# Kernel tuning notes

Hardware: AMD Instinct MI355X
Metric: run time of the kernel (lower is better)

The kernel has to match this reference:

```python
import math
import jax
import jax.numpy as jnp
from jax import lax
import numpy as np

D_MODEL = 1024
BATCH = 16
SEQ = 4096
DEPTH = 4

HEAD_DIM = 64
GRID_W = 64
EPS = 1e-6
NEG_INF = -1e30

NA_HEADS = 4
NA_KH_MAX = 8
NA_KW = 16

DIL_HEADS = 8
DIL_PATTERNS = ((128, 1), (512, 4), (2048, 16))
DIL_BLK = 128

MLA_HEADS = 4
MLA_Q_LORA = 384
MLA_KV_LORA = 256
MLA_NOPE = 64
MLA_ROPE = 32
MLA_V = 64
MLA_BLK = 128
ROPE_THETA = 10000.0

T5_BUCKETS = 32
T5_MAX_DIST = 1024

D_FF = 2816
CONV_W = 3

D_A = NA_HEADS * HEAD_DIM
D_B = DIL_HEADS * HEAD_DIM
D_C = MLA_HEADS * MLA_V
D_MIX = D_A + D_B + D_C
D_IN = 3 * D_A + 3 * D_B + MLA_Q_LORA + MLA_KV_LORA + MLA_ROPE
N_MOD = 6


def rms_norm(x, g):
    xf = x.astype(jnp.float32)
    y = xf * lax.rsqrt(jnp.mean(xf * xf, axis=-1, keepdims=True) + EPS)
    return (y * g.astype(jnp.float32)).astype(x.dtype)


def rope_tables(seq_len):
    inv_freq = jnp.asarray(ROPE_THETA ** (-np.arange(0, MLA_ROPE, 2, dtype=np.float32) / MLA_ROPE), jnp.float32)
    ang = jnp.arange(seq_len, dtype=jnp.float32)[:, None] * inv_freq[None, :]
    return jnp.cos(ang), jnp.sin(ang)


def apply_rope(x, cos, sin):
    half = x.shape[-1] // 2
    x1, x2 = x[..., :half], x[..., half:]
    c = cos[None, :, None, :].astype(x.dtype)
    s = sin[None, :, None, :].astype(x.dtype)
    return jnp.concatenate([x1 * c - x2 * s, x1 * s + x2 * c], axis=-1)


def neighbourhood_attention(q, k, v, rpb):
    B, S, H, Dh = q.shape
    rows = S // GRID_W
    kh = min(NA_KH_MAX, rows)
    qg = q.reshape(B, rows, GRID_W, H, Dh)
    kg = k.reshape(B, rows, GRID_W, H, Dh)
    vg = v.reshape(B, rows, GRID_W, H, Dh)
    col = np.arange(GRID_W)
    c_start = np.clip(col - NA_KW // 2, 0, GRID_W - NA_KW)
    c_idx = c_start[:, None] + np.arange(NA_KW)[None, :]
    d_col = c_idx - col[:, None] + (NA_KW - 1)
    row = np.arange(rows)
    r_start = np.clip(row - kh // 2, 0, rows - kh)
    d_row = r_start[:, None] + np.arange(kh)[None, :] - row[:, None] + (NA_KH_MAX - 1)
    scale = Dh ** -0.5

    def one_row(args):
        r, r0, dr = args
        q_r = lax.dynamic_index_in_dim(qg, r, axis=1, keepdims=False)
        k_r = lax.dynamic_slice_in_dim(kg, r0, kh, axis=1)[:, :, c_idx]
        v_r = lax.dynamic_slice_in_dim(vg, r0, kh, axis=1)[:, :, c_idx]
        bias = rpb[:, dr[:, None, None], d_col[None, :, :]]
        s = jnp.einsum("bwhd,biwjhd->bhwij", q_r, k_r).astype(jnp.float32) * scale
        s = s + jnp.transpose(bias, (0, 2, 1, 3)).astype(jnp.float32)[None]
        p = jax.nn.softmax(s.reshape(B, H, GRID_W, kh * NA_KW), axis=-1)
        p = p.reshape(B, H, GRID_W, kh, NA_KW).astype(v.dtype)
        return jnp.einsum("bhwij,biwjhd->bwhd", p, v_r)

    out = lax.map(one_row, (jnp.arange(rows, dtype=jnp.int32),
                            jnp.asarray(r_start, jnp.int32),
                            jnp.asarray(d_row, jnp.int32)))
    return jnp.transpose(out, (1, 0, 2, 3, 4)).reshape(B, S, H, Dh)


def t5_bucket(rel):
    nb = T5_BUCKETS // 2
    max_exact = nb // 2
    n = np.abs(rel)
    large = max_exact + (np.log(np.maximum(n, 1) / max_exact)
                         / math.log(T5_MAX_DIST / max_exact) * (nb - max_exact)).astype(np.int64)
    large = np.minimum(large, nb - 1)
    return (np.where(rel > 0, nb, 0) + np.where(n < max_exact, n, large)).astype(np.int32)


def dilated_branch(q, k, v, t5_table, window, dilation):
    B, S, H, Dh = q.shape
    d = dilation
    half = window // (2 * d)
    L = S // d
    nblk = -(-L // DIL_BLK)
    Lp = nblk * DIL_BLK
    kb_len = DIL_BLK + 2 * half

    def residue_major(t):
        return jnp.transpose(t.reshape(B, L, d, H, Dh), (0, 2, 1, 3, 4))

    qr = jnp.pad(residue_major(q), ((0, 0), (0, 0), (0, Lp - L), (0, 0), (0, 0)))
    qr = qr.reshape(B, d, nblk, DIL_BLK, H, Dh)
    kv_pad = ((0, 0), (0, 0), (half, Lp - L + half), (0, 0), (0, 0))
    k_idx = np.arange(nblk)[:, None] * DIL_BLK + np.arange(kb_len)[None, :]
    kr = jnp.take(jnp.pad(residue_major(k), kv_pad), k_idx, axis=2)
    vr = jnp.take(jnp.pad(residue_major(v), kv_pad), k_idx, axis=2)

    a = np.arange(DIL_BLK)[:, None]
    j = np.arange(kb_len)[None, :]
    rel_m = j - half - a
    m_key = np.arange(nblk)[:, None, None] * DIL_BLK + (j - half)[None]
    valid = (np.abs(rel_m) <= half)[None] & (m_key >= 0) & (m_key < L)
    bias = jnp.transpose(t5_table[t5_bucket(rel_m * d)], (2, 0, 1)).astype(jnp.float32)

    s = jnp.einsum("brnqhd,brnkhd->brnhqk", qr, kr).astype(jnp.float32) * (Dh ** -0.5)
    s = jnp.where(valid[None, None, :, None], s + bias, NEG_INF)
    lse = jax.nn.logsumexp(s, axis=-1)
    p = jnp.exp(s - lse[..., None]).astype(v.dtype)
    o = jnp.einsum("brnhqk,brnkhd->brnqhd", p, vr)
    o = o.reshape(B, d, Lp, H, Dh)[:, :, :L]
    o = jnp.transpose(o, (0, 2, 1, 3, 4)).reshape(B, S, H, Dh)
    lse = jnp.transpose(lse, (0, 1, 2, 4, 3)).reshape(B, d, Lp, H)[:, :, :L]
    lse = jnp.transpose(lse, (0, 2, 1, 3)).reshape(B, S, H)
    return o, lse


def dilated_attention(q, k, v, t5_table):
    outs, lses = [], []
    for window, dilation in DIL_PATTERNS:
        o, lse = dilated_branch(q, k, v, t5_table, window, dilation)
        outs.append(o)
        lses.append(lse)
    w = jax.nn.softmax(jnp.stack(lses, axis=0), axis=0)
    mixed = jnp.sum(w[..., None] * jnp.stack(outs, axis=0).astype(jnp.float32), axis=0)
    return mixed.astype(q.dtype)


def latent_attention(c_q, c_kv, k_rope_raw, g_q, g_kv, w_uq, w_ukv, cos, sin):
    B, S, _ = c_q.shape
    q = (rms_norm(c_q, g_q) @ w_uq).reshape(B, S, MLA_HEADS, MLA_NOPE + MLA_ROPE)
    q_nope, q_rope = q[..., :MLA_NOPE], apply_rope(q[..., MLA_NOPE:], cos, sin)
    kv = (rms_norm(c_kv, g_kv) @ w_ukv).reshape(B, S, MLA_HEADS, MLA_NOPE + MLA_V)
    k_nope, v = kv[..., :MLA_NOPE], kv[..., MLA_NOPE:]
    k_rope = apply_rope(k_rope_raw[:, :, None, :], cos, sin)[:, :, 0]
    nb = S // MLA_BLK
    scale = (MLA_NOPE + MLA_ROPE) ** -0.5

    def to_blocks(t):
        return jnp.moveaxis(t.reshape(B, nb, MLA_BLK, MLA_HEADS, t.shape[-1]), 1, 0)

    def one_block(args):
        qn, qr = args
        s = jnp.einsum("bqhd,bkhd->bhqk", qn, k_nope) + jnp.einsum("bqhd,bkd->bhqk", qr, k_rope)
        p = jax.nn.softmax(s.astype(jnp.float32) * scale, axis=-1).astype(v.dtype)
        return jnp.einsum("bhqk,bkhd->bqhd", p, v)

    o = lax.map(one_block, (to_blocks(q_nope), to_blocks(q_rope)))
    return jnp.moveaxis(o, 0, 1).reshape(B, S, MLA_HEADS * MLA_V)


def hybrid_mixer(h, w_in, rpb, t5_table, g_q, g_kv, w_uq, w_ukv, w_out, cos, sin):
    B, S, _ = h.shape
    z = h @ w_in
    bounds = [int(b) for b in np.cumsum([D_A, D_A, D_A, D_B, D_B, D_B, MLA_Q_LORA, MLA_KV_LORA])]
    q_a, k_a, v_a, q_b, k_b, v_b, c_q, c_kv, k_rope_raw = jnp.split(z, bounds, axis=-1)

    def heads(t, n):
        return t.reshape(B, S, n, HEAD_DIM)

    o_a = neighbourhood_attention(heads(q_a, NA_HEADS), heads(k_a, NA_HEADS),
                                  heads(v_a, NA_HEADS), rpb).reshape(B, S, D_A)
    o_b = dilated_attention(heads(q_b, DIL_HEADS), heads(k_b, DIL_HEADS),
                            heads(v_b, DIL_HEADS), t5_table).reshape(B, S, D_B)
    o_c = latent_attention(c_q, c_kv, k_rope_raw, g_q, g_kv, w_uq, w_ukv, cos, sin)
    return jnp.concatenate([o_a, o_b, o_c], axis=-1) @ w_out


def conv_ffn(h, w_up, conv_w, conv_b, w_down):
    S = h.shape[1]
    a, g = jnp.split(h @ w_up, 2, axis=-1)
    pad = CONV_W // 2
    gp = jnp.pad(g, ((0, 0), (pad, pad), (0, 0)))
    gc = conv_b
    for i in range(CONV_W):
        gc = gc + gp[:, i:i + S] * conv_w[i]
    return (jax.nn.gelu(gc) * a) @ w_down


def setup_inputs(seed: int = 0) -> dict:
    key = jax.random.key(seed)
    ks = jax.random.split(key, 20)

    def nrm(k, shape, s):
        return jax.random.normal(k, shape, jnp.float32) * s

    def gain(k, shape):
        return 1.0 + 0.05 * jax.random.normal(k, shape, jnp.float32)

    return {
        "x": nrm(ks[0], (BATCH, SEQ, D_MODEL), 1.0),
        "c": nrm(ks[1], (BATCH, D_MODEL), 1.0),
        "w_ada": nrm(ks[2], (DEPTH, D_MODEL, N_MOD * D_MODEL), 0.5 * D_MODEL ** -0.5),
        "b_ada": nrm(ks[3], (DEPTH, N_MOD * D_MODEL), 0.02),
        "g_pre_mix": gain(ks[4], (DEPTH, D_MODEL)),
        "g_post_mix": gain(ks[5], (DEPTH, D_MODEL)),
        "g_pre_ffn": gain(ks[6], (DEPTH, D_MODEL)),
        "g_post_ffn": gain(ks[7], (DEPTH, D_MODEL)),
        "w_in": nrm(ks[8], (DEPTH, D_MODEL, D_IN), D_MODEL ** -0.5),
        "na_rpb": nrm(ks[9], (DEPTH, NA_HEADS, 2 * NA_KH_MAX - 1, 2 * NA_KW - 1), 0.1),
        "t5_table": nrm(ks[10], (T5_BUCKETS, DIL_HEADS), 0.1),
        "mla_g_q": gain(ks[11], (DEPTH, MLA_Q_LORA)),
        "mla_g_kv": gain(ks[12], (DEPTH, MLA_KV_LORA)),
        "w_uq": nrm(ks[13], (DEPTH, MLA_Q_LORA, MLA_HEADS * (MLA_NOPE + MLA_ROPE)), MLA_Q_LORA ** -0.5),
        "w_ukv": nrm(ks[14], (DEPTH, MLA_KV_LORA, MLA_HEADS * (MLA_NOPE + MLA_V)), MLA_KV_LORA ** -0.5),
        "w_out": nrm(ks[15], (DEPTH, D_MIX, D_MODEL), D_MIX ** -0.5),
        "w_up": nrm(ks[16], (DEPTH, D_MODEL, 2 * D_FF), D_MODEL ** -0.5),
        "conv_w": nrm(ks[17], (DEPTH, CONV_W, D_FF), CONV_W ** -0.5),
        "conv_b": nrm(ks[18], (DEPTH, D_FF), 0.02),
        "w_down": nrm(ks[19], (DEPTH, D_FF, D_MODEL), D_FF ** -0.5),
    }


def reference(x, c, w_ada, b_ada, g_pre_mix, g_post_mix, g_pre_ffn, g_post_ffn, w_in, na_rpb,
              t5_table, mla_g_q, mla_g_kv, w_uq, w_ukv, w_out, w_up, conv_w, conv_b, w_down):
    S = x.shape[1]
    cos, sin = rope_tables(S)
    c_act = jax.nn.silu(c)
    for l in range(DEPTH):
        mod = c_act @ w_ada[l] + b_ada[l]
        sh1, sc1, g1, sh2, sc2, g2 = [m[:, None, :] for m in jnp.split(mod, N_MOD, axis=-1)]
        h = rms_norm(x, g_pre_mix[l]) * (1.0 + sc1) + sh1
        y = hybrid_mixer(h, w_in[l], na_rpb[l], t5_table, mla_g_q[l], mla_g_kv[l],
                         w_uq[l], w_ukv[l], w_out[l], cos, sin)
        x = x + g1 * rms_norm(y, g_post_mix[l])
        h = rms_norm(x, g_pre_ffn[l]) * (1.0 + sc2) + sh2
        y = conv_ffn(h, w_up[l], conv_w[l], conv_b[l], w_down[l])
        x = x + g2 * rms_norm(y, g_post_ffn[l])
    return x
```

## Files before the change

kernel.hip:

```cpp
#include <hip/hip_runtime.h>
#include <hip/hip_cooperative_groups.h>
#include <cstdint>
#include <cstdio>
namespace cg = cooperative_groups;

#define LAS __attribute__((address_space(3)))
typedef unsigned short bf16_t;
typedef short bf16x8 __attribute__((ext_vector_type(8)));
typedef short s16x4 __attribute__((ext_vector_type(4)));
typedef float f32x4 __attribute__((ext_vector_type(4)));
typedef float f32x2 __attribute__((ext_vector_type(2)));
typedef unsigned u32x4 __attribute__((ext_vector_type(4)));
typedef unsigned u32x2 __attribute__((ext_vector_type(2)));
typedef __bf16 bf16x2_t __attribute__((ext_vector_type(2)));

constexpr int DM = 1024, NB = 16, SEQ = 4096, MTOK = NB * SEQ, DEPTH = 4;
constexpr int DIN = 2976, ZLD = 3072, DFF = 2816;
constexpr int ZC_QA = 0, ZC_KA = 256, ZC_VA = 512, ZC_QB = 768, ZC_KB = 1280, ZC_VB = 1792, ZC_CQ = 2304, ZC_CKV = 2688, ZC_KR = 2944;
constexpr float EPS = 1e-6f, LOG2E = 1.4426950408889634f;
constexpr int NTHR = 512, NWAVE = 8;
constexpr int S64 = 160, S96 = 224;

constexpr size_t MiB = 1u << 20;
constexpr size_t WS_MOD = 0;
// ... 74 lines not shown
        __builtin_amdgcn_global_load_lds((const unsigned*)((const char*)(gbase) + (voff)[_i]), (LAS unsigned*)(lds + (bufoff) + ldsw + _i * 8192), 16, 0, 0); } while (0)
#define PG8_LDA(dst, b, h) do { _Pragma("unroll") for (int m = 0; m < 4; ++m) _Pragma("unroll") for (int k = 0; k < 2; ++k) dst[m][k] = *(const LAS bf16x8*)(lds + PG8_SA(b, h) + aoff + m * 2048 + k * 1024); } while (0)
#define PG8_LDB(dst, b, h) do { _Pragma("unroll") for (int n = 0; n < 2; ++n) _Pragma("unroll") for (int k = 0; k < 2; ++k) dst[n][k] = *(const LAS bf16x8*)(lds + PG8_SB(b, h) + boff + n * 2048 + k * 1024); } while (0)
#define PG8_MMA(ai, bj, At, Bt) do { __builtin_amdgcn_s_setprio(1); _Pragma("unroll") for (int m = 0; m < 4; ++m) _Pragma("unroll") for (int n = 0; n < 2; ++n) _Pragma("unroll") for (int k = 0; k < 2; ++k) \
        acc[ai][bj][m][n] = __builtin_amdgcn_mfma_f32_16x16x32_bf16(Bt[n][k], At[m][k], acc[ai][bj][m][n], 0, 0, 0); __builtin_amdgcn_s_setprio(0); } while (0)
#define PG8_WAIT_V(n) asm volatile("s_waitcnt vmcnt(" #n ")" ::: "memory")
#define PG8_WAIT_L(n) asm volatile("s_waitcnt lgkmcnt(" #n ")" ::: "memory")
#define PG8_BAR __builtin_amdgcn_s_barrier()
#define PG8_SCHED __builtin_amdgcn_sched_barrier(0)
    Unit cur, nxt; int ui = 0;
    if (!S.next(0, cur)) return;
    f32x4 acc[2][2][4][2];
#pragma unroll
    for (int a = 0; a < 2; ++a)
#pragma unroll
        for (int b = 0; b < 2; ++b)
#pragma unroll
            for (int m = 0; m < 4; ++m)
#pragma unroll
                for (int n = 0; n < 2; ++n) acc[a][b][m][n] = (f32x4){0.f, 0.f, 0.f, 0.f};
    bf16x8 At[4][2], B0[2][2], B1[2][2];
    const char* cA = (const char*)g.A + (size_t)cur.pm * tstepA; const char* cB = (const char*)g.Bt + (size_t)cur.pn * tstepB;
    PG8_STAGE(PG8_SB(0, 0), cB, voffB); PG8_STAGE(PG8_SB(0, 1), cB + hstepB, voffB); PG8_STAGE(PG8_SA(0, 0), cA, voffA); PG8_STAGE(PG8_SA(0, 1), cA + hstepA, voffA);
    if (wr == 1) PG8_BAR;
    PG8_WAIT_V(2); PG8_BAR;
    PG8_STAGE(PG8_SB(1, 0), cB + kstep, voffB); PG8_STAGE(PG8_SA(1, 0), cA + kstep, voffA); PG8_STAGE(PG8_SB(1, 1), cB + hstepB + kstep, voffB);
    PG8_WAIT_V(6); PG8_BAR;
    for (;;) {
        const bool has_next = S.next(ui + 1, nxt);
        const char* nA = has_next ? (const char*)g.A + (size_t)nxt.pm * tstepA : cA; const char* nB = has_next ? (const char*)g.Bt + (size_t)nxt.pn * tstepB : cB;
        for (int t = 0; t < nt; t += 2) {
            const bool last = (t == nt - 2);
            const char* a1 = cA + (size_t)(t + 1) * kstep;
            const char* a2 = last ? nA : cA + (size_t)(t + 2) * kstep; const char* b2 = last ? nB : cB + (size_t)(t + 2) * kstep;
            const char* a3 = a2 + kstep; const char* b3 = b2 + kstep;
            PG8_LDB(B0, 0, 0); PG8_LDB(B1, 0, 1); PG8_SCHED; PG8_LDA(At, 0, 0); PG8_STAGE(PG8_SA(1, 1), a1 + hstepA, voffA);
            PG8_WAIT_V(8); PG8_WAIT_L(0); PG8_BAR; PG8_MMA(0, 0, At, B0); PG8_MMA(0, 1, At, B1); PG8_BAR; PG8_SCHED;
            PG8_LDA(At, 0, 1); PG8_STAGE(PG8_SB(0, 0), b2, voffB); PG8_STAGE(PG8_SB(0, 1), b2 + hstepB, voffB); PG8_STAGE(PG8_SA(0, 0), a2, voffA);
            PG8_WAIT_V(8); PG8_WAIT_L(0); PG8_BAR; PG8_MMA(1, 0, At, B0); PG8_MMA(1, 1, At, B1); PG8_BAR; PG8_SCHED;
            PG8_LDB(B0, 1, 0); PG8_LDB(B1, 1, 1); PG8_SCHED; PG8_LDA(At, 1, 0); PG8_STAGE(PG8_SA(0, 1), a2 + hstepA, voffA);
            PG8_WAIT_V(8); PG8_WAIT_L(0); PG8_BAR; PG8_MMA(0, 0, At, B0); PG8_MMA(0, 1, At, B1); PG8_BAR; PG8_SCHED;
            PG8_LDA(At, 1, 1); PG8_STAGE(PG8_SB(1, 0), b3, voffB); PG8_STAGE(PG8_SB(1, 1), b3 + hstepB, voffB); PG8_STAGE(PG8_SA(1, 0), a3, voffA);
            PG8_WAIT_V(8); PG8_WAIT_L(0); PG8_BAR; PG8_MMA(1, 0, At, B0); PG8_MMA(1, 1, At, B1); PG8_BAR; PG8_SCHED;
        }
        if (wr == 0) PG8_BAR;
        E(acc, cur, wr, wc, fr, fq);
        if (!has_next) break;
#pragma unroll
        for (int a = 0; a < 2; ++a)
#pragma unroll
            for (int b = 0; b < 2; ++b)
#pragma unroll
                for (int m = 0; m < 4; ++m)
#pragma unroll
                    for (int n = 0; n < 2; ++n) acc[a][b][m][n] = (f32x4){0.f, 0.f, 0.f, 0.f};
        cur = nxt; cA = nA; cB = nB; ++ui;
        if (wr == 1) PG8_BAR;
    }
    PG8_WAIT_V(0);
    PG8_BAR;
#undef PG8_SA
#undef PG8_SB
#undef PG8_STAGE
#undef PG8_LDA
#undef PG8_LDB
#undef PG8_MMA
#undef PG8_WAIT_V
#undef PG8_WAIT_L
#undef PG8_BAR
#undef PG8_SCHED
}

struct EpiStore16 {
    static constexpr bool PERM = true;
    bf16_t* O; int ldc;
    __device__ __forceinline__ void operator()(const f32x4 (&acc)[2][2][4][2], const Unit& u, int wr, int wc, int fr, int fq) const {
#pragma unroll
        for (int ai = 0; ai < 2; ++ai)
#pragma unroll
            for (int m = 0; m < 4; ++m) {
                bf16_t* rowp = O + (size_t)(u.pm * BM + ai * HALF + wr * 64 + m * 16 + fr) * ldc + u.pn * BM + wc * 32 + 8 * fq;
#pragma unroll
                for (int bj = 0; bj < 2; ++bj) { const f32x4 v0 = acc[ai][bj][m][0], v1 = acc[ai][bj][m][1];
                    u32x4 w; w.x = pk2(v0[0], v0[1]); w.y = pk2(v0[2], v0[3]); w.z = pk2(v1[0], v1[1]); w.w = pk2(v1[2], v1[3]);
                    *(u32x4*)(rowp + bj * HALF) = w; }
            }
    }
};
struct EpiStore {
    static constexpr bool PERM = true;
    bf16_t* O; int ldc; int ncols; int rope_mode; const float* cosT; const float* sinT;
    __device__ __forceinline__ void operator()(const f32x4 (&acc)[2][2][4][2], const Unit& u, int wr, int wc, int fr, int fq) const {
#pragma unroll
        for (int bj = 0; bj < 2; ++bj) {
            const int cg0 = u.pn * BM + bj * HALF + wc * 32;
            if (cg0 >= ncols) continue;
            const bool rope = (rope_mode == 1) ? (cg0 == ZC_KR) : (rope_mode == 2 ? (((cg0 >> 5) % 3) == 2) : false);
#pragma unroll
            for (int ai = 0; ai < 2; ++ai)
#pragma unroll
                for (int m = 0; m < 4; ++m) {
                    const int row = u.pm * BM + ai * HALF + wr * 64 + m * 16 + fr;
                    f32x4 v0 = acc[ai][bj][m][0], v1 = acc[ai][bj][m][1];
                    if (rope) {
                        const int s = row & (SEQ - 1), ib = 8 * (fq & 1);
                        const f32x4 c0 = *(const f32x4*)(cosT + s * 16 + ib), c1 = *(const f32x4*)(cosT + s * 16 + ib + 4);
                        const f32x4 s0 = *(const f32x4*)(sinT + s * 16 + ib), s1 = *(const f32x4*)(sinT + s * 16 + ib + 4);
                        f32x4 p0, p1;
#pragma unroll
                        for (int e = 0; e < 4; ++e) { p0[e] = __shfl_xor(v0[e], 32); p1[e] = __shfl_xor(v1[e], 32); }
                        if (fq < 2) { v0 = v0 * c0 - p0 * s0; v1 = v1 * c1 - p1 * s1; }
                        else        { v0 = p0 * s0 + v0 * c0; v1 = p1 * s1 + v1 * c1; }
                    }
                    u32x4 w; w.x = pk2(v0[0], v0[1]); w.y = pk2(v0[2], v0[3]); w.z = pk2(v1[0], v1[1]); w.w = pk2(v1[2], v1[3]);
                    *(u32x4*)(O + (size_t)row * ldc + cg0 + 8 * fq) = w;
                }
        }
    }
};

struct EpiNorm {
    static constexpr bool PERM = true;
    const float* xin; float* xout; bf16_t* XN;
    const float* gpost; const float* gpre; const float* modb; int gate_off, sc_off, sh_off;
    float* slot1; unsigned* cnt1; float* slot2; unsigned* cnt2;
    LAS unsigned char* xl;
    __device__ __forceinline__ void rowstat(const f32x4 (&v)[2][2][4][2], const Unit& u, int wr, int wc, int fr, int fq, float* slot, unsigned* cnt) const {
        LAS float* Pp = (LAS float*)xl; LAS float* S = (LAS float*)(xl + 4096);
        const int wid = wr * 4 + wc, tid = wid * 64 + fq * 16 + fr;
#pragma unroll
        for (int ai = 0; ai < 2; ++ai)
#pragma unroll
            for (int m = 0; m < 4; ++m) {
                float ss = 0.f;
#pragma unroll
                for (int bj = 0; bj < 2; ++bj)
#pragma unroll
                    for (int n = 0; n < 2; ++n) { const f32x4 x = v[ai][bj][m][n]; ss += (x[0] * x[0] + x[1] * x[1]) + (x[2] * x[2] + x[3] * x[3]); }
                ss += __shfl_xor(ss, 16); ss += __shfl_xor(ss, 32);
                if (fq == 0) Pp[(ai * HALF + wr * 64 + m * 16 + fr) * 4 + wc] = ss;
            }
        asm volatile("s_waitcnt lgkmcnt(0)" ::: "memory"); __builtin_amdgcn_s_barrier(); asm volatile("" ::: "memory");
        if (tid < 256) {
            const float tot = (Pp[tid * 4 + 0] + Pp[tid * 4 + 1]) + (Pp[tid * 4 + 2] + Pp[tid * 4 + 3]);
            __hip_atomic_store(slot + ((size_t)u.pm * BM + tid) * 4 + u.pn, tot, __ATOMIC_RELAXED, __HIP_MEMORY_SCOPE_AGENT);
        }
        asm volatile("s_waitcnt vmcnt(0)" ::: "memory");
        if (wid < 4 && (tid & 63) == 0) __hip_atomic_fetch_add(cnt + 64 * u.pm, 1u, __ATOMIC_RELAXED, __HIP_MEMORY_SCOPE_AGENT);
        if (wid == 0) {
            unsigned sp = 0;
            while ((unsigned)__builtin_amdgcn_readfirstlane(__hip_atomic_load(cnt + 64 * u.pm, __ATOMIC_RELAXED, __HIP_MEMORY_SCOPE_AGENT)) < 16u) { __builtin_amdgcn_s_sleep(2); if (++sp > (1u << 20)) break; }
            __builtin_amdgcn_fence(__ATOMIC_ACQUIRE, "agent");
        }
        asm volatile("s_waitcnt vmcnt(0) lgkmcnt(0)" ::: "memory"); __builtin_amdgcn_s_barrier(); asm volatile("" ::: "memory");
        if (tid < 256) {
            const float* sp4 = slot + ((size_t)u.pm * BM + tid) * 4;
            const float t0 = __hip_atomic_load(sp4 + 0, __ATOMIC_RELAXED, __HIP_MEMORY_SCOPE_AGENT), t1 = __hip_atomic_load(sp4 + 1, __ATOMIC_RELAXED, __HIP_MEMORY_SCOPE_AGENT);
            const float t2 = __hip_atomic_load(sp4 + 2, __ATOMIC_RELAXED, __HIP_MEMORY_SCOPE_AGENT), t3 = __hip_atomic_load(sp4 + 3, __ATOMIC_RELAXED, __HIP_MEMORY_SCOPE_AGENT);
            S[tid] = rsqrtf(((t0 + t1) + (t2 + t3)) * (1.0f / DM) + EPS);
        }
        asm volatile("s_waitcnt vmcnt(0) lgkmcnt(0)" ::: "memory"); __builtin_amdgcn_s_barrier(); asm volatile("" ::: "memory");
    }
    __device__ __forceinline__ void operator()(f32x4 (&acc)[2][2][4][2], const Unit& u, int wr, int wc, int fr, int fq) const {
        const LAS float* S = (const LAS float*)(xl + 4096);
        const float* md = modb + (size_t)(u.pm >> 4) * 6144;
        rowstat(acc, u, wr, wc, fr, fq, slot1, cnt1);
// ... 313 lines not shown
            if (r < IT_UP) { transpose_item(P.in[I_WUP] + (size_t)l * DM * 2 * DFF, DM, 2 * DFF, (bf16_t*)(wl + WL_UP), nullptr, scr, r, lane); continue; } r -= IT_UP;
            if (r < IT_DOWN) { transpose_item(P.in[I_WDOWN] + (size_t)l * DFF * DM, DFF, DM, (bf16_t*)(wl + WL_DOWN), nullptr, scr, r, lane); continue; } r -= IT_DOWN;
            if (r < IT_UQ) { transpose_item(P.in[I_WUQ] + (size_t)l * 384 * 384, 384, 384, (bf16_t*)(wl + WL_UQ), P.in[I_GQ] + l * 384, scr, r, lane); continue; } r -= IT_UQ;
            transpose_item(P.in[I_WUKV] + (size_t)l * 256 * 512, 256, 512, (bf16_t*)(wl + WL_UKV), P.in[I_GKV] + l * 256, scr, r, lane);
        }
        {
            constexpr int PZ_IN = 96 * 1024 / 8, PZ_UQ = 128 * 384 / 8, PZ_L = PZ_IN + PZ_UQ;
            const u32x4 z4 = {0u, 0u, 0u, 0u};
            for (int it = bid * NTHR + tid; it < DEPTH * PZ_L; it += G * NTHR) {
                const int l = it / PZ_L, r = it % PZ_L;
                unsigned char* wl = ws + WS_W + (size_t)l * WL_STRIDE;
                if (r < PZ_IN) *(u32x4*)(wl + WL_IN + (size_t)DIN * DM * 2 + (size_t)r * 16) = z4;
                else *(u32x4*)(wl + WL_UQ + (size_t)384 * 384 * 2 + (size_t)(r - PZ_IN) * 16) = z4;
            }
        }
        for (int it = bid * NTHR + tid; it < SEQ * 16; it += G * NTHR) {
            const int s = it >> 4, i = it & 15;
            const float invf = powf(10000.0f, -(float)(2 * i) / 32.0f);
            const float ang = (float)s * invf;
            const double t = (double)ang * 0.15915494309189535;
            const float fr = (float)(t - floor(t));
            cosT[it] = __builtin_amdgcn_cosf(fr); sinT[it] = __builtin_amdgcn_sinf(fr);
        }
        for (int it = bid * NTHR + tid; it < 3 * 8 * 129; it += G * NTHR) {
            const int p = it / (8 * 129), h = (it / 129) % 8, idx = it % 129, rel = idx - 64, n = rel < 0 ? -rel : rel;
            const int bk = (int)T5B[p][n] + (rel > 0 ? 16 : 0);
            lutg[(p * 8 + h) * 132 + idx] = P.in[I_T5][bk * 8 + h] * LOG2E;
        }
        __syncthreads();
        for (int pair = bid; pair < 96; pair += G) {
            const int l = pair / 24, nc = pair % 24, ks = wave;
#pragma unroll 4
            for (int e = lane; e < 2048; e += 64) { const int b = e >> 7, k = e & 127; const float cv = P.in[I_C][b * DM + ks * 128 + k]; scr[e] = cv / (1.0f + __expf(-cv)); }
            asm volatile("s_waitcnt lgkmcnt(0)" ::: "memory");
            f32x4 accm[16];
#pragma unroll
            for (int b = 0; b < 16; ++b) accm[b] = (f32x4){0.f, 0.f, 0.f, 0.f};
            const float* wp = P.in[I_WADA] + ((size_t)l * DM + ks * 128) * 6144 + nc * 256 + 4 * lane;
#pragma unroll 4
            for (int k = 0; k < 128; ++k) {
                const f32x4 w = *(const f32x4*)(wp + (size_t)k * 6144);
#pragma unroll
                for (int b = 0; b < 16; ++b) accm[b] = accm[b] + w * scr[b * 128 + k];
            }
            asm volatile("s_waitcnt lgkmcnt(0)" ::: "memory");
#pragma unroll
            for (int b = 0; b < 16; ++b) *(LAS f32x4*)(scr + b * 256 + 4 * lane) = accm[b];
            __syncthreads();
            const LAS float* part = (const LAS float*)lds;
#pragma unroll
            for (int j = 0; j < 8; ++j) {
                const int o = tid + NTHR * j, b = o >> 8, n = o & 255;
                float sum = P.in[I_BADA][l * 6144 + nc * 256 + n];
#pragma unroll
                for (int w = 0; w < 8; ++w) sum += part[w * 4096 + o];
                modp[((size_t)l * 16 + b) * 6144 + nc * 256 + n] = sum;
            }
            __syncthreads();
        }
    }
    GSYNC();
    { LOCAL_IDS
    for (int row = gw; row < MTOK; row += 4 * NGW)
        rowwise_rows<4>(row, NGW, P.in[I_X], nullptr, nullptr, 0, modp, nullptr, P.in[I_GPREMIX], 1024, 0, XN, lane);
    }
    GSYNC();

    for (int l = 0; l < DEPTH; ++l) {
        unsigned char* wl = ws + WS_W + (size_t)l * WL_STRIDE;
        const float* modl = modp + (size_t)l * 16 * 6144;
        {
            pg8::Gemm g{XN, (const bf16_t*)(wl + WL_IN), MTOK, ZLD, DM, DM}; pg8::StaticOrder S; S.init(MTOK, ZLD, G, bid);
            pg8::EpiStore E{Z, ZLD, ZLD, 1, cosT, sinT};
            pg8::gemm_phase(lds, g, S, E, wave_s);
        }
        GSYNC();
        {
            pg8::Gemm g{Z + ZC_CQ, (const bf16_t*)(wl + WL_UQ), MTOK, 512, 384, ZLD}; pg8::StaticOrder S; S.init(MTOK, 512, G, bid);
            pg8::EpiStore E{QB, 384, 384, 2, cosT, sinT};
            pg8::gemm_phase(lds, g, S, E, wave_s);
        }
        {
            pg8::Gemm g{Z + ZC_CKV, (const bf16_t*)(wl + WL_UKV), MTOK, 512, 256, ZLD}; pg8::StaticOrder S; S.init(MTOK, 512, G, bid);
            pg8::EpiStore16 E{KVB, 512};
            pg8::gemm_phase(lds, g, S, E, wave_s);
        }
        { LOCAL_IDS
        for (int row0 = gw; row0 < MTOK; row0 += 4 * NGW) {
            u32x4 v0[4], v1[4];
#pragma unroll
            for (int r = 0; r < 4; ++r) { const bf16_t* zr = Z + (size_t)(row0 + r * NGW) * ZLD + ZC_CQ; v0[r] = *(const u32x4*)(zr + 8 * lane);
                v1[r] = (u32x4){0u, 0u, 0u, 0u}; if (lane < 16) v1[r] = *(const u32x4*)(zr + 8 * (lane + 64)); }
#pragma unroll
            for (int r = 0; r < 4; ++r) {
                const u32x4 a = v0[r], c = v1[r];
                const float s0 = bflo(a.x) * bflo(a.x) + bfhi(a.x) * bfhi(a.x) + bflo(a.y) * bflo(a.y) + bfhi(a.y) * bfhi(a.y) + bflo(a.z) * bflo(a.z) + bfhi(a.z) * bfhi(a.z) + bflo(a.w) * bflo(a.w) + bfhi(a.w) * bfhi(a.w);
                const float s1 = bflo(c.x) * bflo(c.x) + bfhi(c.x) * bfhi(c.x) + bflo(c.y) * bflo(c.y) + bfhi(c.y) * bfhi(c.y) + bflo(c.z) * bflo(c.z) + bfhi(c.z) * bfhi(c.z) + bflo(c.w) * bflo(c.w) + bfhi(c.w) * bfhi(c.w);
                float sq = lane < 48 ? s0 : 0.f, sk = (lane < 48 ? 0.f : s0) + s1;
                sq = wave_sum(sq); sk = wave_sum(sk);
                if (lane == 0) { const int row = row0 + r * NGW; rq[row] = rsqrtf(sq * (1.0f / 384.0f) + EPS); rkv[row] = rsqrtf(sk * (1.0f / 256.0f) + EPS); }
            }
        } }
        {
            LOCAL_IDS
            LAS unsigned char* Kl = lds; LAS unsigned char* Vl = lds + 400 * S64; LAS float* biasL = (LAS float*)(lds + 2 * 400 * S64);
            const int i = lane & 15, g4 = lane >> 4, w16 = 16 * wave;
            const int per = (24 * 256 + G - 1) / G, u0 = bid * per, u1 = min(u0 + per, 24 * 256);
            u32x4 pk[6], pvv[6], pq[2][2];
            if (tid < S64) { const u32x4 z4 = {0u, 0u, 0u, 0u}; *(LAS u32x4*)(Kl + 384 * S64 + tid * 16) = z4; *(LAS u32x4*)(Vl + 384 * S64 + tid * 16) = z4; }
            auto decode = [&](int unit, int& p, int& h, int& b, int& r, int& mb, int& dl) {
                const int ph = unit >> 8, rest = unit & 255; p = ph >> 3; h = ph & 7; b = rest >> 4; const int rm = rest & 15;
                dl = 2 * p; const int nmb = 16 >> dl; r = rm / nmb; mb = rm % nmb; };
            auto issue = [&](int unit) {
                int p, h, b, r, mb, dl; decode(unit, p, h, b, r, mb, dl);
                const int L = SEQ >> dl;
                const bf16_t* zb = Z + (size_t)b * SEQ * ZLD + 64 * h;
#pragma unroll
                for (int it = 0; it < 6; ++it) {
                    const int c = tid + NTHR * it, row = c >> 3, ch = c & 7, mk = 256 * mb - 64 + row;
                    pk[it] = (u32x4){0u, 0u, 0u, 0u}; pvv[it] = (u32x4){0u, 0u, 0u, 0u};
                    if (mk >= 0 && mk < L) { const bf16_t* src = zb + (size_t)((mk << dl) + r) * ZLD + 8 * ch; pk[it] = *(const u32x4*)(src + ZC_KB); pvv[it] = *(const u32x4*)(src + ZC_VB); }
                }
#pragma unroll
                for (int t = 0; t < 2; ++t) { const int tq = ((256 * mb + 128 * t + w16 + i) << dl) + r;
                    const bf16_t* qp = zb + (size_t)tq * ZLD + ZC_QB + 8 * g4; pq[t][0] = *(const u32x4*)qp; pq[t][1] = *(const u32x4*)(qp + 32); }
            };
            auto commit = [&]() {
#pragma unroll
                for (int it = 0; it < 6; ++it) { const int c = tid + NTHR * it, row = c >> 3, ch = c & 7;
                    *(LAS u32x4*)(Kl + row * S64 + ch * 16) = pk[it]; *(LAS u32x4*)(Vl + row * S64 + ch * 16) = pvv[it]; }
            };
            int cur_ph = -1;
            issue(min(u0, 24 * 256 - 1));
            for (int unit = u0; unit < u1; ++unit) {
                int p, h, b, r, mb, dl; decode(unit, p, h, b, r, mb, dl);
                const int L = SEQ >> dl, nmb = 16 >> dl;
                commit();
                if ((unit >> 8) != cur_ph) {
                    cur_ph = unit >> 8;
                    const float* lg = lutg + cur_ph * 132;
                    for (int e = tid; e < 2560; e += NTHR) { const int st = e >> 9, ln = (e >> 3) & 63, jj = e & 7;
                        const int rel = 32 * st + 4 * (ln >> 4) + (jj & 3) + 16 * (jj >> 2) - 64 - (ln & 15); const bool ok = (rel >= -64) && (rel <= 64);
                        biasL[e] = ok ? lg[min(max(rel + 64, 0), 128)] : -INFINITY; }
                }
                bf16x8 qf[2][1][2]; f32x4 o[2][1][4]; float mr[2][1], lr[2][1];
#pragma unroll
                for (int t = 0; t < 2; ++t) {
                    qf[t][0][0] = __builtin_bit_cast(bf16x8, scale_bf8(pq[t][0], 0.125f * LOG2E)); qf[t][0][1] = __builtin_bit_cast(bf16x8, scale_bf8(pq[t][1], 0.125f * LOG2E));
                    mr[t][0] = 0.f; lr[t][0] = 0.f;
#pragma unroll
                    for (int db = 0; db < 4; ++db) o[t][0][db] = (f32x4){0.f, 0.f, 0.f, 0.f};
                }
                __syncthreads();
                if (unit + 1 < u1) issue(unit + 1);
                const bool edge = (mb == 0) || (mb == nmb - 1);
#pragma unroll 1
                for (int st = 0; st < 5; ++st) {
                    auto bm = [&](f32x4& s0, f32x4& s1, int kb, int) {
                        const LAS f32x4* bp = (const LAS f32x4*)(biasL + (st * 64 + lane) * 8);
                        s0 = s0 + bp[0]; s1 = s1 + bp[1];
                        if (edge) {
#pragma unroll
                            for (int j = 0; j < 4; ++j) { const int mk0 = 256 * mb - 64 + kb + 4 * g4 + j, mk1 = mk0 + 16;
                                if (mk0 < 0 || mk0 >= L) s0[j] = -INFINITY; if (mk1 < 0 || mk1 >= L) s1[j] = -INFINITY; }
                        }
                    };
#pragma unroll
                    for (int t = 0; t < 2; ++t) attn_step<2, 1, S64>(Kl, Vl, 128 * t + w16 + 32 * st, qf[t], o[t], mr[t], lr[t], lane, bm);
                }
#pragma unroll
                for (int t = 0; t < 2; ++t) {
                    const int tq = ((256 * mb + 128 * t + w16 + i) << dl) + r;
                    float lt = lr[t][0]; lt += __shfl_xor(lt, 16); lt += __shfl_xor(lt, 32);
                    const float inv = 1.0f / lt;
                    bf16_t* op = PART + ((size_t)p * MTOK + (size_t)b * SEQ + tq) * 512 + 64 * h + 4 * g4;
#pragma unroll
                    for (int db = 0; db < 4; ++db) { u32x2 w; w.x = pk2(o[t][0][db][0] * inv, o[t][0][db][1] * inv); w.y = pk2(o[t][0][db][2] * inv, o[t][0][db][3] * inv); *(u32x2*)(op + 16 * db) = w; }
                    if (g4 == 0) lse[((size_t)p * MTOK + (size_t)b * SEQ + tq) * 8 + h] = mr[t][0] + __log2f(lt);
                }
                __syncthreads();
            }
        }
        GSYNC();
        {
            LOCAL_IDS
            constexpr int KB_BYTES = 128 * S96, BUF_BYTES = 128 * S96 + 128 * S64;
            const int i = lane & 15, g4 = lane >> 4;
            const float qscale = 0.10206207261596575f * LOG2E;
            for (int unit = bid; unit < 1024; unit += G) {
                const int b = unit >> 6, h = (unit >> 4) & 3, qb = unit & 15;
                const size_t tb = (size_t)b * SEQ;
                bf16x8 qf[2][3];
#pragma unroll
                for (int t = 0; t < 2; ++t) { const size_t row = tb + qb * 256 + 32 * wave + 16 * t + i; const float sc = rq[row] * qscale;
                    const bf16_t* qp = QB + row * 384 + 96 * h + 8 * g4;
#pragma unroll
                    for (int ks = 0; ks < 3; ++ks) qf[t][ks] = load_q(qp + 32 * ks, sc); }
                f32x4 o[2][4];
#pragma unroll
                for (int t = 0; t < 2; ++t)
#pragma unroll
                    for (int db = 0; db < 4; ++db) o[t][db] = (f32x4){0.f, 0.f, 0.f, 0.f};
                u32x4 pre[5]; unsigned prs;
                auto issue = [&](int c) {
                    int t2 = tid; asm volatile("" : "+v"(t2));
                    const unsigned offKV = (unsigned)(t2 >> 3) * 1024u + (unsigned)(t2 & 7) * 16u, offZ = (unsigned)(t2 >> 2) * (unsigned)(ZLD * 2) + (unsigned)(t2 & 3) * 16u;
                    const size_t key0 = tb + (size_t)c * 128;
                    const char* kvb = (const char*)(KVB + key0 * 512 + 128 * h);
                    pre[0] = *(const u32x4*)(kvb + offKV); pre[1] = *(const u32x4*)(kvb + 65536 + offKV);
                    pre[2] = *(const u32x4*)(kvb + 128 + offKV); pre[3] = *(const u32x4*)(kvb + 128 + 65536 + offKV);
                    pre[4] = *(const u32x4*)((const char*)(Z + key0 * ZLD + ZC_KR) + offZ);
                    prs = pk2(rkv[key0 + (t2 >> 3)], rkv[key0 + 64 + (t2 >> 3)]);
                };
                auto commit = [&](int buf) {
                    int t2 = tid; asm volatile("" : "+v"(t2));
                    const int ldsK = (t2 >> 3) * S96 + (t2 & 7) * 16, ldsV = KB_BYTES + (t2 >> 3) * S64 + (t2 & 7) * 16, ldsR = (t2 >> 2) * S96 + 128 + (t2 & 3) * 16;
                    LAS unsigned char* base = lds + buf * BUF_BYTES;
                    *(LAS u32x4*)(base + ldsK) = scale_bf8(pre[0], bflo(prs)); *(LAS u32x4*)(base + ldsK + 64 * S96) = scale_bf8(pre[1], bfhi(prs));
                    *(LAS u32x4*)(base + ldsV) = scale_bf8(pre[2], bflo(prs)); *(LAS u32x4*)(base + ldsV + 64 * S64) = scale_bf8(pre[3], bfhi(prs));
                    *(LAS u32x4*)(base + ldsR) = pre[4];
                };
                constexpr float THR = 8.0f;
                bf16x8 kf[6]; f32x4 s0[2], s1[2], negm[2], lacc[2];
                const bf16x8 ones = {0x3f80, 0x3f80, 0x3f80, 0x3f80, 0x3f80, 0x3f80, 0x3f80, 0x3f80};
#pragma unroll
                for (int t = 0; t < 2; ++t) { negm[t] = (f32x4){0.f, 0.f, 0.f, 0.f}; lacc[t] = (f32x4){0.f, 0.f, 0.f, 0.f}; }
                auto kload = [&](LAS const unsigned char* Kl, int kb) {
                    LAS const unsigned char* kp = Kl + (kb + i) * S96 + g4 * 16;
#pragma unroll
                    for (int ks = 0; ks < 3; ++ks) { kf[2 * ks] = *(LAS const bf16x8*)(kp + ks * 64); kf[2 * ks + 1] = *(LAS const bf16x8*)(kp + 16 * S96 + ks * 64); }
                };
                auto qkm = [&]() {
#pragma unroll
                    for (int t = 0; t < 2; ++t) {
                        s0[t] = __builtin_amdgcn_mfma_f32_16x16x32_bf16(kf[0], qf[t][0], negm[t], 0, 0, 0);
                        s1[t] = __builtin_amdgcn_mfma_f32_16x16x32_bf16(kf[1], qf[t][0], negm[t], 0, 0, 0);
                    }
#pragma unroll
                    for (int ks = 1; ks < 3; ++ks)
#pragma unroll
                        for (int t = 0; t < 2; ++t) {
                            s0[t] = __builtin_amdgcn_mfma_f32_16x16x32_bf16(kf[2 * ks], qf[t][ks], s0[t], 0, 0, 0);
                            s1[t] = __builtin_amdgcn_mfma_f32_16x16x32_bf16(kf[2 * ks + 1], qf[t][ks], s1[t], 0, 0, 0);
                        }
                };
                auto smpv = [&](LAS const unsigned char* vp) {
                    bf16x8 pb[2];
#pragma unroll
                    for (int t = 0; t < 2; ++t) {
                        float mx = __builtin_fmaxf(__builtin_fmaxf(s0[t][0], s0[t][1]), s0[t][2]);
                        mx = __builtin_fmaxf(__builtin_fmaxf(mx, s0[t][3]), s1[t][0]);
                        mx = __builtin_fmaxf(__builtin_fmaxf(mx, s1[t][1]), s1[t][2]);
                        mx = __builtin_fmaxf(mx, s1[t][3]);
                        if (__any(mx > THR)) {
                            mx = fmaxf(mx, __shfl_xor(mx, 16)); mx = fmaxf(mx, __shfl_xor(mx, 32));
                            const float dl = fmaxf(mx, 0.f);
                            const float alpha = __builtin_amdgcn_exp2f(-dl);
                            negm[t] = negm[t] - dl;
                            lacc[t] = lacc[t] * alpha;
#pragma unroll
                            for (int db = 0; db < 4; ++db) o[t][db] = o[t][db] * alpha;
                            s0[t] = s0[t] - dl; s1[t] = s1[t] - dl;
                        }
                        u32x4 w;
                        w.x = pk2(__builtin_amdgcn_exp2f(s0[t][0]), __builtin_amdgcn_exp2f(s0[t][1])); w.y = pk2(__builtin_amdgcn_exp2f(s0[t][2]), __builtin_amdgcn_exp2f(s0[t][3]));
                        w.z = pk2(__builtin_amdgcn_exp2f(s1[t][0]), __builtin_amdgcn_exp2f(s1[t][1])); w.w = pk2(__builtin_amdgcn_exp2f(s1[t][2]), __builtin_amdgcn_exp2f(s1[t][3]));
                        pb[t] = __builtin_bit_cast(bf16x8, w);
                    }
#pragma unroll
                    for (int t = 0; t < 2; ++t) lacc[t] = __builtin_amdgcn_mfma_f32_16x16x32_bf16(ones, pb[t], lacc[t], 0, 0, 0);
#pragma unroll
                    for (int db = 0; db < 4; ++db) {
                        const s16x4 lo = vtr(vp + db * 32), hi = vtr(vp + 16 * S64 + db * 32);
                        const bf16x8 va = {lo[0], lo[1], lo[2], lo[3], hi[0], hi[1], hi[2], hi[3]};
#pragma unroll
                        for (int t = 0; t < 2; ++t) o[t][db] = __builtin_amdgcn_mfma_f32_16x16x32_bf16(va, pb[t], o[t][db], 0, 0, 0);
                    }
                };
#define MLA_VP(VL, KBV) ((VL) + ((KBV) + 4 * g4 + (i >> 2)) * S64 + (i & 3) * 8)
#define MLA_STEP(KLN, KBN, VL, KBV) do { kload(KLN, KBN); __builtin_amdgcn_sched_barrier(0); smpv(MLA_VP(VL, KBV)); qkm(); __builtin_amdgcn_sched_barrier(0); } while (0)
                issue(0); commit(0); issue(1);
                __syncthreads();
                kload(lds, 0); qkm();
                int bc = 0;
                for (int c = 0; c < 32; ++c) {
                    const int bn = (bc == 2) ? 0 : bc + 1;
                    if (c + 1 < 32) commit(bn);
                    if (c + 2 < 32) issue(c + 2);
                    LAS const unsigned char* Kl = lds + bc * BUF_BYTES; LAS const unsigned char* Vl = Kl + KB_BYTES;
                    MLA_STEP(Kl, 32, Vl, 0);
                    MLA_STEP(Kl, 64, Vl, 32);
                    MLA_STEP(Kl, 96, Vl, 64);
                    __syncthreads();
                    if (c + 1 < 32) { MLA_STEP(lds + bn * BUF_BYTES, 0, Vl, 96); }
                    else { smpv(MLA_VP(Vl, 96)); }
                    bc = bn;
                }
#undef MLA_STEP
#undef MLA_VP
                __syncthreads();
#pragma unroll
                for (int t = 0; t < 2; ++t) {
                    const float inv = 1.0f / lacc[t][0];
                    bf16_t* op = OB + (tb + qb * 256 + 32 * wave + 16 * t + i) * DM + 768 + 64 * h + 4 * g4;
#pragma unroll
                    for (int db = 0; db < 4; ++db) { u32x2 w; w.x = pk2(o[t][db][0] * inv, o[t][db][1] * inv); w.y = pk2(o[t][db][2] * inv, o[t][db][3] * inv); *(u32x2*)(op + 16 * db) = w; }
                }
            }
        }
        {
            LOCAL_IDS
            LAS unsigned char* Kl = lds; LAS unsigned char* Vl = lds + 2 * 128 * S64; LAS float* lutl = (LAS float*)(lds + 4 * 128 * S64);
            const int i = lane & 15, g4 = lane >> 4, hh = wave >> 2, ct = wave & 3;
            const int cbase = ct == 0 ? 0 : (ct == 1 ? 8 : (ct == 2 ? 24 : 32));
            const float* rpb = P.in[I_RPB] + (size_t)l * 4 * 465;
            for (int e = tid; e < 1860; e += NTHR) lutl[e] = rpb[e] * LOG2E;
            int bid2 = bid; asm volatile("" : "+s"(bid2));
            const int per = (2048 + G - 1) / G, u0 = min(bid2 * per, 2047), u1 = min(bid2 * per + per, 2048), nf = (u1 - u0) * 4;
            const int qc = 16 * ct + i, cs = min(max(qc - 8, 0), 48);
            u32x4 pk[4], pvv[4], pq[2];
            auto issue = [&](int f) {
                const int unit = u0 + (f >> 2), c = f & 3, b = unit >> 7, rr = (unit >> 1) & 63, hp = unit & 1;
                const int r0 = min(max(rr - 4, 0), 56), tk0 = (r0 + 2 * c) * 64;
                const bf16_t* zb = Z + (size_t)b * SEQ * ZLD;
#pragma unroll
                for (int it = 0; it < 4; ++it) {
                    const int e = tid + NTHR * it, h2 = e >> 10, row = (e >> 3) & 127, ch = e & 7;
                    const bf16_t* src = zb + (size_t)(tk0 + row) * ZLD + 64 * (2 * hp + h2) + 8 * ch;
                    pk[it] = *(const u32x4*)(src + ZC_KA); pvv[it] = *(const u32x4*)(src + ZC_VA);
                }
                if (c == 0) { const bf16_t* qp = zb + (size_t)(rr * 64 + qc) * ZLD + ZC_QA + 64 * (2 * hp + hh) + 8 * g4; pq[0] = *(const u32x4*)qp; pq[1] = *(const u32x4*)(qp + 32); }
            };
            auto commit = [&]() {
#pragma unroll
                for (int it = 0; it < 4; ++it) { const int e = tid + NTHR * it, h2 = e >> 10, row = (e >> 3) & 127, ch = e & 7;
                    *(LAS u32x4*)(Kl + (h2 * 128 + row) * S64 + ch * 16) = pk[it]; *(LAS u32x4*)(Vl + (h2 * 128 + row) * S64 + ch * 16) = pvv[it]; }
            };
            bf16x8 qf[1][2]; f32x4 o[1][4]; float mr[1] = {0.f}, lr[1] = {0.f};
            qf[0][0] = (bf16x8){0, 0, 0, 0, 0, 0, 0, 0}; qf[0][1] = qf[0][0];
#pragma unroll
            for (int db = 0; db < 4; ++db) o[0][db] = (f32x4){0.f, 0.f, 0.f, 0.f};
            issue(0);
            for (int f = 0; f < nf; ++f) {
                const int unit = u0 + (f >> 2), c = f & 3, b = unit >> 7, rr = (unit >> 1) & 63, hp = unit & 1, head = 2 * hp + hh;
                const int r0 = min(max(rr - 4, 0), 56);
                commit();
                if (c == 0) {
                    qf[0][0] = __builtin_bit_cast(bf16x8, scale_bf8(pq[0], 0.125f * LOG2E)); qf[0][1] = __builtin_bit_cast(bf16x8, scale_bf8(pq[1], 0.125f * LOG2E));
                    mr[0] = 0.f; lr[0] = 0.f;
#pragma unroll
                    for (int db = 0; db < 4; ++db) o[0][db] = (f32x4){0.f, 0.f, 0.f, 0.f};
                }
                __syncthreads();
                if (f + 1 < nf) issue(f + 1);
#pragma unroll
                for (int kr = 0; kr < 2; ++kr) {
                    const int dr = (r0 + 2 * c + kr) - rr + 7;
                    const LAS float* lrow = lutl + head * 465 + dr * 31;
                    auto bm = [&](f32x4& s0, f32x4& s1, int, int) {
#pragma unroll
                        for (int j = 0; j < 4; ++j) {
                            { const int kc = cbase + 4 * g4 + j; const bool ok = (kc >= cs) && (kc < cs + 16); const int idx = min(max(kc - qc + 15, 0), 30);
                              s0[j] = ok ? s0[j] + lrow[idx] : -INFINITY; }
                            { const int kc = cbase + 16 + 4 * g4 + j; const bool ok = (kc >= cs) && (kc < cs + 16); const int idx = min(max(kc - qc + 15, 0), 30);
                              s1[j] = ok ? s1[j] + lrow[idx] : -INFINITY; }
                        }
                    };
                    attn_step<2, 1, S64>(Kl + hh * 128 * S64, Vl + hh * 128 * S64, kr * 64 + cbase, qf, o, mr, lr, lane, bm);
                }
                if (c == 3) {
                    float lt = lr[0]; lt += __shfl_xor(lt, 16); lt += __shfl_xor(lt, 32);
                    const float inv = 1.0f / lt;
                    bf16_t* op = OB + ((size_t)b * SEQ + rr * 64 + qc) * DM + 64 * head + 4 * g4;
#pragma unroll
                    for (int db = 0; db < 4; ++db) { u32x2 w; w.x = pk2(o[0][db][0] * inv, o[0][db][1] * inv); w.y = pk2(o[0][db][2] * inv, o[0][db][3] * inv); *(u32x2*)(op + 16 * db) = w; }
                }
// ... 83 lines not shown
```

Baseline: 12.27 ms.

## Fold kv RMSNorm scale into up-projection epilogue and DMA MLA tiles into LDS

The kv up-projection epilogue now recomputes the per-row RMS of the compressed kv latent and multiplies the output by it. The MLA attention loop can then drop its register-staged load, scale and LDS store of K/V and the rope key, and instead issue direct global-to-LDS loads (global_load_lds) into a triple buffer with explicit vmcnt waits. This removes the register round-trip and the scaling VALU work in the attention hot loop. In exchange, the epilogue re-reads 256 latent columns per row, and the copy now completes behind a full vmcnt(0) wait before each barrier.

```diff
diff --git a/kernel.hip b/kernel.hip
--- a/kernel.hip
+++ b/kernel.hip
@@ -180,6 +180,30 @@
                 bf16_t* rowp = O + (size_t)(u.pm * BM + ai * HALF + wr * 64 + m * 16 + fr) * ldc + u.pn * BM + wc * 32 + 8 * fq;
 #pragma unroll
                 for (int bj = 0; bj < 2; ++bj) { const f32x4 v0 = acc[ai][bj][m][0], v1 = acc[ai][bj][m][1];
+                    u32x4 w; w.x = pk2(v0[0], v0[1]); w.y = pk2(v0[2], v0[3]); w.z = pk2(v1[0], v1[1]); w.w = pk2(v1[2], v1[3]);
+                    *(u32x4*)(rowp + bj * HALF) = w; }
+            }
+    }
+};
+struct EpiStoreKV {
+    static constexpr bool PERM = true;
+    bf16_t* O; int ldc; const bf16_t* Zc;
+    __device__ __forceinline__ void operator()(const f32x4 (&acc)[2][2][4][2], const Unit& u, int wr, int wc, int fr, int fq) const {
+#pragma unroll
+        for (int ai = 0; ai < 2; ++ai)
+#pragma unroll
+            for (int m = 0; m < 4; ++m) {
+                const int row = u.pm * BM + ai * HALF + wr * 64 + m * 16 + fr;
+                const bf16_t* zr = Zc + (size_t)row * ZLD + 64 * fq;
+                float ss = 0.f;
+#pragma unroll
+                for (int c = 0; c < 8; ++c) { const u32x4 v = *(const u32x4*)(zr + 8 * c);
+                    ss += (bflo(v.x) * bflo(v.x) + bfhi(v.x) * bfhi(v.x)) + (bflo(v.y) * bflo(v.y) + bfhi(v.y) * bfhi(v.y)) + (bflo(v.z) * bflo(v.z) + bfhi(v.z) * bfhi(v.z)) + (bflo(v.w) * bflo(v.w) + bfhi(v.w) * bfhi(v.w)); }
+                ss += __shfl_xor(ss, 16); ss += __shfl_xor(ss, 32);
+                const float r = rsqrtf(ss * (1.0f / 256.0f) + EPS);
+                bf16_t* rowp = O + (size_t)row * ldc + u.pn * BM + wc * 32 + 8 * fq;
+#pragma unroll
+                for (int bj = 0; bj < 2; ++bj) { const f32x4 v0 = acc[ai][bj][m][0] * r, v1 = acc[ai][bj][m][1] * r;
                     u32x4 w; w.x = pk2(v0[0], v0[1]); w.y = pk2(v0[2], v0[3]); w.z = pk2(v1[0], v1[1]); w.w = pk2(v1[2], v1[3]);
                     *(u32x4*)(rowp + bj * HALF) = w; }
             }
@@ -659,7 +683,7 @@
         }
         {
             pg8::Gemm g{Z + ZC_CKV, (const bf16_t*)(wl + WL_UKV), MTOK, 512, 256, ZLD}; pg8::StaticOrder S; S.init(MTOK, 512, G, bid);
-            pg8::EpiStore16 E{KVB, 512};
+            pg8::EpiStoreKV E{KVB, 512, Z + ZC_CKV};
             pg8::gemm_phase(lds, g, S, E, wave_s);
         }
         { LOCAL_IDS
@@ -684,7 +708,7 @@
             const int i = lane & 15, g4 = lane >> 4, w16 = 16 * wave;
             const int per = (24 * 256 + G - 1) / G, u0 = bid * per, u1 = min(u0 + per, 24 * 256);
             u32x4 pk[6], pvv[6], pq[2][2];
-            if (tid < S64) { const u32x4 z4 = {0u, 0u, 0u, 0u}; *(LAS u32x4*)(Kl + 384 * S64 + tid * 16) = z4; *(LAS u32x4*)(Vl + 384 * S64 + tid * 16) = z4; }
+            if (tid < S64) { unsigned zz = 0u; asm volatile("" : "+v"(zz)); const u32x4 z4 = {zz, zz, zz, zz}; *(LAS u32x4*)(Kl + 384 * S64 + tid * 16) = z4; *(LAS u32x4*)(Vl + 384 * S64 + tid * 16) = z4; }
             auto decode = [&](int unit, int& p, int& h, int& b, int& r, int& mb, int& dl) {
                 const int ph = unit >> 8, rest = unit & 255; p = ph >> 3; h = ph & 7; b = rest >> 4; const int rm = rest & 15;
                 dl = 2 * p; const int nmb = 16 >> dl; r = rm / nmb; mb = rm % nmb; };
@@ -778,24 +802,26 @@
                 for (int t = 0; t < 2; ++t)
 #pragma unroll
                     for (int db = 0; db < 4; ++db) o[t][db] = (f32x4){0.f, 0.f, 0.f, 0.f};
-                u32x4 pre[5]; unsigned prs;
-                auto issue = [&](int c) {
-                    int t2 = tid; asm volatile("" : "+v"(t2));
-                    const unsigned offKV = (unsigned)(t2 >> 3) * 1024u + (unsigned)(t2 & 7) * 16u, offZ = (unsigned)(t2 >> 2) * (unsigned)(ZLD * 2) + (unsigned)(t2 & 3) * 16u;
+                unsigned doff[6]; unsigned dz = 0u;
+#pragma unroll
+                for (int j = 0; j < 6; ++j) {
+                    const int pc = wave + 8 * j;
+                    if (pc < 28) { const int off = pc * 1024 + lane * 16, row = off / S96, col = off - row * S96;
+                        if (col >= 128 && col < 192) { doff[j] = (unsigned)(row * (ZLD * 2) + (col - 128)); dz |= 1u << j; }
+                        else doff[j] = (unsigned)(row * 1024 + (col < 128 ? col : 0)); }
+                    else { const int off = (pc - 28) * 1024 + lane * 16, row = off / S64, col = off - row * S64;
+                        doff[j] = (unsigned)(row * 1024 + 128 + (col < 128 ? col : 0)); }
+                }
+                auto dma = [&](int c, int buf) {
                     const size_t key0 = tb + (size_t)c * 128;
                     const char* kvb = (const char*)(KVB + key0 * 512 + 128 * h);
-                    pre[0] = *(const u32x4*)(kvb + offKV); pre[1] = *(const u32x4*)(kvb + 65536 + offKV);
-                    pre[2] = *(const u32x4*)(kvb + 128 + offKV); pre[3] = *(const u32x4*)(kvb + 128 + 65536 + offKV);
-                    pre[4] = *(const u32x4*)((const char*)(Z + key0 * ZLD + ZC_KR) + offZ);
-                    prs = pk2(rkv[key0 + (t2 >> 3)], rkv[key0 + 64 + (t2 >> 3)]);
-                };
-                auto commit = [&](int buf) {
-                    int t2 = tid; asm volatile("" : "+v"(t2));
-                    const int ldsK = (t2 >> 3) * S96 + (t2 & 7) * 16, ldsV = KB_BYTES + (t2 >> 3) * S64 + (t2 & 7) * 16, ldsR = (t2 >> 2) * S96 + 128 + (t2 & 3) * 16;
-                    LAS unsigned char* base = lds + buf * BUF_BYTES;
-                    *(LAS u32x4*)(base + ldsK) = scale_bf8(pre[0], bflo(prs)); *(LAS u32x4*)(base + ldsK + 64 * S96) = scale_bf8(pre[1], bfhi(prs));
-                    *(LAS u32x4*)(base + ldsV) = scale_bf8(pre[2], bflo(prs)); *(LAS u32x4*)(base + ldsV + 64 * S64) = scale_bf8(pre[3], bfhi(prs));
-                    *(LAS u32x4*)(base + ldsR) = pre[4];
+                    const char* zkr = (const char*)(Z + key0 * ZLD + ZC_KR);
+#pragma unroll
+                    for (int j = 0; j < 6; ++j) {
+                        const int pc = wave + 8 * j;
+                        const char* src = (((dz >> j) & 1u) ? zkr : kvb) + doff[j];
+                        __builtin_amdgcn_global_load_lds((const unsigned*)src, (LAS unsigned*)(lds + buf * BUF_BYTES + pc * 1024), 16, 0, 0);
+                    }
                 };
                 constexpr float THR = 8.0f;
                 bf16x8 kf[6]; f32x4 s0[2], s1[2], negm[2], lacc[2];
@@ -856,19 +882,19 @@
                 };
 #define MLA_VP(VL, KBV) ((VL) + ((KBV) + 4 * g4 + (i >> 2)) * S64 + (i & 3) * 8)
 #define MLA_STEP(KLN, KBN, VL, KBV) do { kload(KLN, KBN); __builtin_amdgcn_sched_barrier(0); smpv(MLA_VP(VL, KBV)); qkm(); __builtin_amdgcn_sched_barrier(0); } while (0)
-                issue(0); commit(0); issue(1);
-                __syncthreads();
+                dma(0, 0); dma(1, 1);
+                asm volatile("s_waitcnt vmcnt(0)" ::: "memory"); __syncthreads();
                 kload(lds, 0); qkm();
                 int bc = 0;
                 for (int c = 0; c < 32; ++c) {
-                    const int bn = (bc == 2) ? 0 : bc + 1;
-                    if (c + 1 < 32) commit(bn);
-                    if (c + 2 < 32) issue(c + 2);
+                    const int bn = (bc == 2) ? 0 : bc + 1, bp = (bc == 0) ? 2 : bc - 1;
                     LAS const unsigned char* Kl = lds + bc * BUF_BYTES; LAS const unsigned char* Vl = Kl + KB_BYTES;
                     MLA_STEP(Kl, 32, Vl, 0);
                     MLA_STEP(Kl, 64, Vl, 32);
                     MLA_STEP(Kl, 96, Vl, 64);
+                    asm volatile("s_waitcnt vmcnt(0)" ::: "memory");
                     __syncthreads();
+                    if (c + 2 < 32) dma(c + 2, bp);
                     if (c + 1 < 32) { MLA_STEP(lds + bn * BUF_BYTES, 0, Vl, 96); }
                     else { smpv(MLA_VP(Vl, 96)); }
                     bc = bn;
```

Measured after the change: 12.11 ms. Within noise of the previous version (-1.3%).
